# Performance work log

Hardware: AMD Instinct MI355X
Metric: run time of the kernel (lower is better)

Reference implementation:

```python
import math
import jax, jax.numpy as jnp
from jax import lax
import numpy as np

D_MODEL = 1024
BATCH = 4
SEQ = 4096
DEPTH = 2

GRID_W = 64
CTX_LEN = 256
N_MOD = 9
D_FF = 2816
EPS = 1e-6
ROPE_BASE = 10000.0
RET_WIDTH = D_MODEL // 2
RET_HEADS = 4
RET_HEAD_DIM = RET_WIDTH // RET_HEADS
RET_CHUNK = 128
S5_WIDTH = D_MODEL - RET_WIDTH
S5_GROUP = 16
S5_GROUPS = S5_WIDTH // S5_GROUP
S5_STATE = 64
S5_DT_MIN = 0.001
S5_DT_MAX = 0.1
AB_IN_WIDTH = 4 * RET_WIDTH + S5_WIDTH
NA_HEADS = 16
NA_HEAD_DIM = D_MODEL // NA_HEADS
NA_KH_MAX = 8
NA_KW = 16
NA_QBLOCK_W = 16
NA_KSPAN_W = 2 * NA_KW
NEG_INF = -1e30


def rms_norm(x, g):
    xf = x.astype(jnp.float32)
    y = xf * lax.rsqrt(jnp.mean(xf * xf, axis=-1, keepdims=True) + EPS)
    return (y * g.astype(jnp.float32)).astype(x.dtype)


def modulate(x, g, shift, scale):
    return rms_norm(x, g) * (1 + scale) + shift


def swiglu(h, w1, w2):
    a, b = jnp.split(h @ w1, 2, axis=-1)
    return (jax.nn.silu(a) * b) @ w2


def axial_rope(x, row, col):
    dh = x.shape[-1]
    half = dh // 2
    quarter = half // 2
    inv = ROPE_BASE ** (-jnp.arange(0, half, 2, dtype=jnp.float32) / half)

    def rot(xp, pos):
        ang = pos.astype(jnp.float32)[:, None] * inv[None, :]
        cos = jnp.cos(ang)[None, :, None, :].astype(x.dtype)
        sin = jnp.sin(ang)[None, :, None, :].astype(x.dtype)
        x1, x2 = xp[..., :quarter], xp[..., quarter:]
        return jnp.concatenate([x1 * cos - x2 * sin, x2 * cos + x1 * sin], axis=-1)

    return jnp.concatenate([rot(x[..., :half], row), rot(x[..., half:], col)], axis=-1)


def retention_scan(q, k, v, log_gamma, s0):
    B, H, L, dk = q.shape
    dv = v.shape[-1]
    C = RET_CHUNK
    N = L // C
    qc = q.reshape(B, H, N, C, dk)
    kc = k.reshape(B, H, N, C, dk)
    vc = v.reshape(B, H, N, C, dv)
    pos = jnp.arange(C, dtype=jnp.float32)
    lg = log_gamma[:, None]
    diff = pos[:, None] - pos[None, :]
    dmask = jnp.where(diff >= 0, jnp.exp(lg[:, :, None] * jnp.maximum(diff, 0.0)), 0.0)
    inner = jnp.einsum('bhnid,bhnjd->bhnij', qc, kc) * dmask[None, :, None]
    o_inner = jnp.einsum('bhnij,bhnje->bhnie', inner, vc)
    k_w = jnp.exp(lg * (C - 1 - pos))
    kv = jnp.einsum('bhnjd,bhnje->nbhde', kc * k_w[None, :, None, :, None], vc)
    chunk_decay = jnp.exp(log_gamma * C)[None, :, None, None]

    def step(s, kv_n):
        return chunk_decay * s + kv_n, s

    s_final, s_prev = lax.scan(step, s0, kv)
    q_w = jnp.exp(lg * (pos + 1.0))
    o_cross = jnp.einsum('bhnid,nbhde->bhnie', qc * q_w[None, :, None, :, None], s_prev)
    return (o_inner + o_cross).reshape(B, H, L, dv), s_final


def retention_mixer(q_l, k_l, v_l, g_l, q_c, k_c, v_c, g_c, decay_logit, row, col, need_ctx):
    def heads(t):
        return t.reshape(t.shape[0], t.shape[1], RET_HEADS, RET_HEAD_DIM)

    def tr(t):
        return jnp.swapaxes(t, 1, 2).astype(jnp.float32)

    kscale = RET_HEAD_DIM ** -0.5
    ql = tr(axial_rope(heads(q_l), row, col))
    kl = tr(axial_rope(heads(k_l), row, col) * kscale)
    vl = tr(heads(v_l))
    qc = tr(heads(q_c))
    kc = tr(heads(k_c) * kscale)
    vc = tr(heads(v_c))
    log_gamma = jax.nn.log_sigmoid(decay_logit.astype(jnp.float32))
    s0 = jnp.zeros((q_l.shape[0], RET_HEADS, RET_HEAD_DIM, RET_HEAD_DIM), jnp.float32)

    def flip(t):
        return jnp.flip(t, axis=2)

    oc_f, sc_f = retention_scan(qc, kc, vc, log_gamma[0], s0)
    oc_b, sc_b = retention_scan(flip(qc), flip(kc), flip(vc), log_gamma[1], s0)
    ol_f, _ = retention_scan(ql, kl, vl, log_gamma[0], sc_f)
    ol_b, _ = retention_scan(flip(ql), flip(kl), flip(vl), log_gamma[1], sc_b)

    def finish(o, g):
        o = o * lax.rsqrt(jnp.mean(o * o, axis=-1, keepdims=True) + EPS)
        Bo, Ho, Lo, do = o.shape
        o = jnp.swapaxes(o, 1, 2).reshape(Bo, Lo, Ho * do)
        return (o * jax.nn.silu(g.astype(jnp.float32))).astype(g.dtype)

    y_l = finish(ol_f + flip(ol_b), g_l)
    y_c = finish(oc_f + flip(oc_b), g_c) if need_ctx else None
    return y_l, y_c


def _ssm_combine(e1, e2):
    a1, b1 = e1
    a2, b2 = e2
    return a1 * a2, a2 * b1 + b2


def ssm_scan(lam_bar, bu):
    a = jnp.broadcast_to(lam_bar, bu.shape)
    _, xs = lax.associative_scan(_ssm_combine, (a, bu), axis=1)
    return xs


def s5_mixer(u_lat, u_ctx, lam_re, lam_im, log_dt, b_re, b_im, c_re, c_im, d_skip, glu_w, glu_b, need_ctx):
    B, L, _ = u_lat.shape
    Lc = u_ctx.shape[1]
    ul = u_lat.astype(jnp.float32).reshape(B, L, S5_GROUPS, S5_GROUP)
    uc = u_ctx.astype(jnp.float32).reshape(B, Lc, S5_GROUPS, S5_GROUP)
    dsk = d_skip.astype(jnp.float32).reshape(S5_GROUPS, S5_GROUP)
    ys_l = dsk * ul
    ys_c = dsk * uc
    for direction in range(2):
        lam = lax.complex(jnp.minimum(lam_re[direction].astype(jnp.float32), -1e-4),
                          lam_im[direction].astype(jnp.float32))
        dt = jnp.exp(log_dt[direction].astype(jnp.float32))[:, None]
        lam_bar = jnp.exp(lam * dt)
        b_bar = ((lam_bar - 1.0) / lam)[..., None] * lax.complex(
            b_re[direction].astype(jnp.float32), b_im[direction].astype(jnp.float32))
        c_mat = lax.complex(c_re[direction].astype(jnp.float32), c_im[direction].astype(jnp.float32))
        if direction == 0:
            order = lambda t: t
        else:
            order = lambda t: jnp.flip(t, axis=1)
        bu_c = jnp.einsum('gpk,blgk->blgp', b_bar, order(uc).astype(jnp.complex64))
        x_c = ssm_scan(lam_bar, bu_c)
        bu_l = jnp.einsum('gpk,blgk->blgp', b_bar, order(ul).astype(jnp.complex64))
        bu_l = bu_l.at[:, 0].add(lam_bar * x_c[:, -1])
        x_l = ssm_scan(lam_bar, bu_l)
        ys_l = ys_l + order(jnp.einsum('gkp,blgp->blgk', c_mat, x_l).real)
        if need_ctx:
            ys_c = ys_c + order(jnp.einsum('gkp,blgp->blgk', c_mat, x_c).real)

    def glu(y, Ly):
        y = jax.nn.gelu(y.reshape(B, Ly, S5_WIDTH))
        y = y * jax.nn.sigmoid(y @ glu_w.astype(jnp.float32) + glu_b.astype(jnp.float32))
        return y.astype(u_lat.dtype)

    y_l = glu(ys_l, L)
    y_c = glu(ys_c, Lc) if need_ctx else None
    return y_l, y_c


def ab_mixer(h_lat, h_ctx, w_in, w_out, decay_logit, lam_re, lam_im, log_dt, b_re, b_im,
             c_re, c_im, d_skip, glu_w, glu_b, row, col, need_ctx):
    cuts = [RET_WIDTH, 2 * RET_WIDTH, 3 * RET_WIDTH, 4 * RET_WIDTH]
    ql, kl, vl, gl, ul = jnp.split(h_lat @ w_in, cuts, axis=-1)
    qc, kc, vc, gc, uc = jnp.split(h_ctx @ w_in, cuts, axis=-1)
    r_l, r_c = retention_mixer(ql, kl, vl, gl, qc, kc, vc, gc, decay_logit, row, col, need_ctx)
    s_l, s_c = s5_mixer(ul, uc, lam_re, lam_im, log_dt, b_re, b_im, c_re, c_im, d_skip, glu_w, glu_b, need_ctx)
    y_l = jnp.concatenate([r_l, s_l], axis=-1) @ w_out
    y_c = (jnp.concatenate([r_c, s_c], axis=-1) @ w_out) if need_ctx else None
    return y_l, y_c


def na_mixer(h_lat, h_ctx, w_qkv, w_o, rpb, need_ctx):
    B, S, _ = h_lat.shape
    rows = S // GRID_W
    kh = min(NA_KH_MAX, rows)
    H, dh = NA_HEADS, NA_HEAD_DIM
    scale = dh ** -0.5
    q, k, v = jnp.split(h_lat @ w_qkv, 3, axis=-1)
    qc, kc, vc = jnp.split(h_ctx @ w_qkv, 3, axis=-1)
    q_g = q.reshape(B, rows, GRID_W, H, dh) * scale
    k_g = k.reshape(B, rows, GRID_W, H, dh)
    v_g = v.reshape(B, rows, GRID_W, H, dh)
    k_c = kc.reshape(B, -1, H, dh)
    v_c = vc.reshape(B, -1, H, dh)
    n_cb = GRID_W // NA_QBLOCK_W
    row_start = jnp.clip(jnp.arange(rows) - kh // 2, 0, rows - kh)
    qcol = np.arange(GRID_W).reshape(n_cb, NA_QBLOCK_W)
    kcol0 = np.clip(np.arange(n_cb) * NA_QBLOCK_W - NA_KW // 2, 0, GRID_W - NA_KSPAN_W)
    kcol = kcol0[:, None] + np.arange(NA_KSPAN_W)
    wstart = np.clip(qcol - NA_KW // 2, 0, GRID_W - NA_KW)
    kc3 = kcol[:, None, :]
    col_valid = jnp.asarray((kc3 >= wstart[..., None]) & (kc3 < wstart[..., None] + NA_KW))
    col_rel = np.clip(kc3 - qcol[..., None], -(NA_KW - 1), NA_KW - 1) + NA_KW - 1
    bias_cols = rpb.astype(jnp.float32)[:, :, col_rel]
    n_loc = kh * NA_KSPAN_W

    def row_block(args):
        r, r0, q_r = args
        k_rows = lax.dynamic_slice_in_dim(k_g, r0, kh, axis=1)
        v_rows = lax.dynamic_slice_in_dim(v_g, r0, kh, axis=1)
        k_blk = k_rows[:, :, kcol]
        v_blk = v_rows[:, :, kcol]
        qb = q_r.reshape(B, n_cb, NA_QBLOCK_W, H, dh)
        s_loc = jnp.einsum('bjqhd,bijlhd->bhjqil', qb, k_blk).astype(jnp.float32)
        rel_r = r0 + jnp.arange(kh) - r + NA_KH_MAX - 1
        bias = jnp.moveaxis(bias_cols[:, rel_r], 1, 3)
        s_loc = jnp.where(col_valid[:, :, None, :], s_loc + bias, NEG_INF)
        s_ctx = jnp.einsum('bjqhd,bkhd->bhjqk', qb, k_c).astype(jnp.float32)
        s = jnp.concatenate([s_loc.reshape(B, H, n_cb, NA_QBLOCK_W, n_loc), s_ctx], axis=-1)
        p = jax.nn.softmax(s, axis=-1).astype(v_g.dtype)
        p_loc = p[..., :n_loc].reshape(B, H, n_cb, NA_QBLOCK_W, kh, NA_KSPAN_W)
        p_ctx = p[..., n_loc:]
        o = (jnp.einsum('bhjqil,bijlhd->bjqhd', p_loc, v_blk)
             + jnp.einsum('bhjqk,bkhd->bjqhd', p_ctx, v_c))
        return o.reshape(B, GRID_W, H * dh)

    o = lax.map(row_block, (jnp.arange(rows), row_start, jnp.moveaxis(q_g, 1, 0)))
    y_l = jnp.moveaxis(o, 0, 1).reshape(B, S, H * dh) @ w_o
    y_c = None
    if need_ctx:
        q_cc = qc.reshape(B, -1, H, dh) * scale
        s = jnp.einsum('bqhd,bkhd->bhqk', q_cc, k_c).astype(jnp.float32)
# ... rest of the reference not shown
```

## Files before the change

kernel.hip:

```cpp
#include <hip/hip_runtime.h>
#include <hip/hip_cooperative_groups.h>
#include <cstdio>
#include <cstdint>
namespace cg = cooperative_groups;

constexpr int DM = 1024, NB = 4, SEQ = 4096, CTXL = 256, FF = 2816, NMOD = 9;
constexpr int ML = NB * SEQ, MC = NB * CTXL, MT = ML + MC;
constexpr int MODW = NMOD * DM;
constexpr float EPS = 1e-6f;

namespace pg8 {
#define PG8_LAS __attribute__((address_space(3)))
typedef unsigned short bf16_t;
typedef short bf16x8 __attribute__((ext_vector_type(8)));
typedef float f32x4 __attribute__((ext_vector_type(4)));
typedef unsigned u32x4 __attribute__((ext_vector_type(4)));
constexpr int BM = 256, BK = 64, HALF = 128, HTB = HALF * BK * 2  , STAGE_BYTES = 8 * HTB, NXCD = 8, WGM = 8;

__host__ __device__ __forceinline__ int lds_byte(int r, int c) { const int st = (r >> 4) * 2 + (c >> 5), rr = r & 15, cc = c & 31, ob = rr * 64 + cc * 2; return st * 1024 + (ob ^ (((ob >> 9) & 1) << 5)); }
__host__ __device__ __forceinline__ void stage_rc(int b, int& R, int& C) { const int st = b / 1024, sb = b % 1024, swz = sb ^ (((sb >> 9) & 1) << 5); R = (st >> 1) * 16 + swz / 64; C = (st & 1) * 32 + (swz % 64) / 2; }
__host__ __device__ __forceinline__ int perm32(int rho) { const int n = rho >> 4, i = rho & 15; return 8 * (i >> 2) + 4 * n + (i & 3); }

struct Unit { int pm, pn, k0, nt, split, which; };
struct Gemm { const bf16_t* A; const bf16_t* Bt; int M, N, K; const bf16_t* A2; const bf16_t* Bt2; };

struct StaticOrder {
    int nM, nN, nwg, G, c, ntk;
    __host__ __device__ void init(int M, int N, int G_, int c_, int K_ = 0) { nM = M / BM; nN = N / BM; nwg = nM * nN; G = G_; c = c_; ntk = K_ / BK; }
    __host__ __device__ bool next(int i, Unit& u) const {
        const long L = (long)i * G + c; if (L >= nwg) return false;
        int wgid = (int)L; { const int q = nwg / NXCD, r = nwg % NXCD, xcd = wgid % NXCD, off = wgid / NXCD; wgid = (xcd < r ? xcd * (q + 1) : r * (q + 1) + (xcd - r) * q) + off; }
        const int nig = WGM * nN, gid = wgid / nig, fm = gid * WGM, gsz = (nM - fm) < WGM ? (nM - fm) : WGM;
        u.pm = fm + ((wgid % nig) % gsz); u.pn = (wgid % nig) / gsz; u.k0 = 0; u.nt = ntk; u.split = 0; u.which = 0; return true;
    }
    __device__ __forceinline__ void a_ready(const Unit&) const {}
    __device__ __forceinline__ void done(const Unit&) const {}
};

struct SplitCtxOrder {
    StaticOrder lat; int nN, nsplit, ntp, npieces, G, c;
    __host__ __device__ void init(int MLAT, int MCTX, int N, int K, int G_, int c_, int nsplit_) { lat.init(MLAT, N, G_, c_, K); nN = N / BM; nsplit = nsplit_; ntp = (K / BK) / nsplit_; npieces = (MCTX / BM) * nN * nsplit_; G = G_; c = c_; }
    __host__ __device__ bool next(int i, Unit& u) const {
        const long L = (long)i * G + c;
        if (L < lat.nwg) return lat.next(i, u);
        const int q = (int)(L - lat.nwg); if (q >= npieces) return false;
        const int ks = q % nsplit, t = q / nsplit; u.pn = t % nN; u.pm = lat.nM + t / nN; u.k0 = ks * ntp; u.nt = ntp; u.split = 1; u.which = 0; return true;
    }
    __device__ __forceinline__ void a_ready(const Unit&) const {}
    __device__ __forceinline__ void done(const Unit&) const {}
};

struct QkVtOrder {
    int G, c, ntk; static constexpr int NLATQK = (ML / BM) * 8, NCTXK = (MC / BM) * 4, NVT = 4 * (MT / BM);
    __host__ __device__ void init(int K, int G_, int c_) { G = G_; c = c_; ntk = K / BK; }
    __host__ __device__ bool next(int i, Unit& u) const {
        long L = (long)i * G + c; if (L >= NLATQK + NCTXK + NVT) return false;
        u.k0 = 0; u.nt = ntk; u.split = 0;
        if (L < NLATQK) { u.which = 0; u.pm = (int)(L >> 3); u.pn = (int)(L & 7); return true; } L -= NLATQK;
        if (L < NVT) { u.which = 1; u.pm = (int)(L & 3); u.pn = (int)(L >> 2); return true; } L -= NVT;
        u.which = 0; u.pm = ML / BM + (int)(L >> 2); u.pn = 4 + (int)(L & 3); return true;
    }
    __device__ __forceinline__ void a_ready(const Unit&) const {}
    __device__ __forceinline__ void done(const Unit&) const {}
};

__device__ __forceinline__ unsigned cvt_pk_bf16(float lo, float hi) { unsigned r; asm volatile("v_cvt_pk_bf16_f32 %0, %1, %2" : "=v"(r) : "v"(lo), "v"(hi)); return r; }
__device__ __forceinline__ float bf_lo(unsigned w) { return __uint_as_float(w << 16); }
__device__ __forceinline__ float bf_hi(unsigned w) { return __uint_as_float(w & 0xffff0000u); }
__device__ __forceinline__ float fsilu(float a) { return a * __builtin_amdgcn_rcpf(1.0f + __expf(-a)); }
__device__ __forceinline__ float fsigmoid(float a) { return __builtin_amdgcn_rcpf(1.0f + __expf(-a)); }

__device__ __forceinline__ void wt_store16(const void* base, unsigned off, u32x4 v) {
    const __amdgpu_buffer_rsrc_t rs = __builtin_amdgcn_make_buffer_rsrc((void*)base, 0, 0x7fffffff, 0x00020000);
    __builtin_amdgcn_raw_buffer_store_b128(v, rs, off, 0, 16);
}
struct EpiSwiglu {
    static constexpr bool PERM = true, AFTER_DRAIN = false;
    bf16_t* O; int ldo;
    __device__ __forceinline__ void operator()(const f32x4 (&acc)[2][2][4][2], const Unit& u, int wr, int wc, int fr, int fq) const {
        const int row0 = u.pm * BM + wr * 64 + fr, col0 = u.pn * HALF + wc * 32 + 8 * fq;
#pragma unroll
        for (int ai = 0; ai < 2; ++ai)
#pragma unroll
            for (int m = 0; m < 4; ++m) {
                bf16_t* rowp = O + (size_t)(row0 + ai * HALF + m * 16) * ldo + col0;
                float h[8];
#pragma unroll
                for (int n = 0; n < 2; ++n)
#pragma unroll
                    for (int i = 0; i < 4; ++i) { const float a = acc[ai][0][m][n][i], b = acc[ai][1][m][n][i]; h[4 * n + i] = fsilu(a) * b; }
                u32x4 w; w.x = cvt_pk_bf16(h[0], h[1]); w.y = cvt_pk_bf16(h[2], h[3]); w.z = cvt_pk_bf16(h[4], h[5]); w.w = cvt_pk_bf16(h[6], h[7]);
                *(u32x4*)rowp = w;
            }
    }
};

struct EpiResid {
// ... 680 lines not shown
            const bf16x8 ka = *(const LAS bf16x8*)(lds + 32768 + off_b(ja, 4 * ks + g)), kb = *(const LAS bf16x8*)(lds + 32768 + off_b(ja + 4, 4 * ks + g));
            sa = MFMA16(ka, qf[ks], sa); sb = MFMA16(kb, qf[ks], sb);
        }
        f32x4 pa, pb;
#pragma unroll
        for (int r = 0; r < 4; ++r) {
            const int j0 = 32 * jt + 8 * g + r, d0 = iq - j0, d1 = d0 - 4;
            const float w0 = (d0 >= 0 ? __builtin_amdgcn_exp2f(l2f * (float)d0) : 0.f) + (d0 <= 0 ? __builtin_amdgcn_exp2f(-l2b * (float)d0) : 0.f);
            const float w1 = (d1 >= 0 ? __builtin_amdgcn_exp2f(l2f * (float)d1) : 0.f) + (d1 <= 0 ? __builtin_amdgcn_exp2f(-l2b * (float)d1) : 0.f);
            pa[r] = sa[r] * w0; pb[r] = sb[r] * w1;
        }
        const bf16x8 pf = pack8(pa, pb);
#pragma unroll
        for (int c = 0; c < 8; ++c) { const bf16x8 vf = tr_frag(lds, lane, c, jt); acco[c] = MFMA16(pf, vf, acco[c]); }
    }
    float ff[4], fb[4];
#pragma unroll
    for (int r = 0; r < 4; ++r) { const int i = 16 * wave + 4 * g + r; ff[r] = __builtin_amdgcn_exp2f(l2f * (float)(i + 1)); fb[r] = __builtin_amdgcn_exp2f(l2b * (float)(128 - i)); }
    float ss[4] = {0.f, 0.f, 0.f, 0.f};
#pragma unroll
    for (int c = 0; c < 8; ++c) {
        f32x4 t1 = (f32x4){0.f, 0.f, 0.f, 0.f}, t2 = t1;
#pragma unroll
        for (int ks = 0; ks < 4; ++ks) {
            const unsigned o = off_b(16 * c + fr, 4 * ks + g);
            t1 = MFMA16(qf[ks], *(const LAS bf16x8*)(lds + 65536 + o), t1); t2 = MFMA16(qf[ks], *(const LAS bf16x8*)(lds + 98304 + o), t2);
        }
#pragma unroll
        for (int r = 0; r < 4; ++r) { const float o = acco[c][r] + ff[r] * t1[r] + fb[r] * t2[r]; acco[c][r] = o; ss[r] = fmaf(o, o, ss[r]); }
    }
#pragma unroll
    for (int r = 0; r < 4; ++r) { float v = ss[r]; v += __shfl_xor(v, 1); v += __shfl_xor(v, 2); v += __shfl_xor(v, 4); v += __shfl_xor(v, 8); ss[r] = rsqrtf(v * (1.0f / 128.0f) + EPS); }
    __syncthreads();
    LAS unsigned short* ost = (LAS unsigned short*)(lds + 32768 + wave * 4096);
#pragma unroll
    for (int r = 0; r < 4; ++r)
#pragma unroll
        for (int c = 0; c < 8; ++c) ost[(4 * g + r) * 128 + 16 * c + fr] = (unsigned short)f2bf(acco[c][r] * ss[r]);
    asm volatile("s_waitcnt lgkmcnt(0)" ::: "memory");
    bf16* YM = (bf16*)(a->ws + WS_XN);
#pragma unroll
    for (int it = 0; it < 4; ++it) {
        const int n = lane + 64 * it, rr = n >> 4, ch = n & 15; const size_t row = (size_t)(row0 + 16 * wave + rr);
        const v4u ov = *(const LAS v4u*)(ost + rr * 128 + 8 * ch), gv = *(const v4u*)(QKVG + row * 2048 + 1536 + 128 * h + 8 * ch);
        v4u y;
        y.x = cvtpk(blo(ov.x) * pg8::fsilu(blo(gv.x)), bhi(ov.x) * pg8::fsilu(bhi(gv.x))); y.y = cvtpk(blo(ov.y) * pg8::fsilu(blo(gv.y)), bhi(ov.y) * pg8::fsilu(bhi(gv.y)));
        y.z = cvtpk(blo(ov.z) * pg8::fsilu(blo(gv.z)), bhi(ov.z) * pg8::fsilu(bhi(gv.z))); y.w = cvtpk(blo(ov.w) * pg8::fsilu(blo(gv.w)), bhi(ov.w) * pg8::fsilu(bhi(gv.w)));
        *(v4u*)(YM + row * DM + 128 * h + 8 * ch) = y;
    }
    __syncthreads();
}

__device__ __forceinline__ int s5_row0(int b, int c) { return c < 4 ? ML + b * CTXL + 64 * c : b * SEQ + 64 * (c - 4); }
constexpr int S5_WLDS = 12288;

__device__ __forceinline__ void s5_bu_block(const bf16x8 (&bbm)[8], const bf16* urow  , LAS unsigned char* bu, int fr, int gq) {
    bf16x8 uf = (bf16x8){0, 0, 0, 0, 0, 0, 0, 0};
    if (gq < 2) uf = *(const bf16x8*)urow;
#pragma unroll
    for (int j = 0; j < 8; ++j) {
        const f32x4 d = MFMA16(bbm[j], uf, ((f32x4){0.f, 0.f, 0.f, 0.f}));
        *(LAS v2u*)(bu + fr * 256 + (((2 * j + (gq >> 1)) ^ fr) * 16) + (gq & 1) * 8) = (v2u){cvtpk(d[0], d[1]), cvtpk(d[2], d[3])};
    }
    asm volatile("s_waitcnt lgkmcnt(0)" ::: "memory");
}
#define S5_BUREAD(tl_) ({ const unsigned w_ = *(const LAS unsigned*)(bu + (tl_) * 256 + (((p >> 2) ^ (tl_)) * 16) + (p & 3) * 4); (f32x2){blo(w_), bhi(w_)}; })
#define S5_UPD(bu_)  { const f32x2 xs_ = (f32x2){xv.y, xv.x}; xv = lrr * xv + (lmi * xs_ + (bu_)); }

__device__ __forceinline__ void s1_unit(KArgs a, LAS unsigned char* wl, int wu, int lane) {
    const int c = wu % 68, bgd = wu / 68, dir = bgd & 1, g = (bgd >> 1) & 31, b = bgd >> 6, dg = dir * 32 + g, p = lane, fr = lane & 15, gq = lane >> 4;
    LAS unsigned char* bu = wl;
    const f32x2 lb = ((const f32x2*)(a->ws + WS_LB))[dg * 64 + p]; const f32x2 lrr = (f32x2){lb.x, lb.x}, lmi = (f32x2){-lb.y, lb.y};
    bf16x8 bbm[8];
#pragma unroll
    for (int j = 0; j < 8; ++j) { bbm[j] = (bf16x8){0, 0, 0, 0, 0, 0, 0, 0}; if (gq < 2) bbm[j] = *(const bf16x8*)((const bf16*)(a->ws + WS_BBM) + ((size_t)dg * 128 + 16 * j + fr) * 16 + 8 * gq); }
    const bf16* ub = (const bf16*)(a->ws + WS_U) + (size_t)(s5_row0(b, c) + fr) * 512 + 16 * g + 8 * (gq & 1);
    f32x2 xv = (f32x2){0.f, 0.f};
    for (int blk = 0; blk < 4; ++blk) {
        const int tb = dir ? 3 - blk : blk;
        s5_bu_block(bbm, ub + (size_t)(16 * tb) * 512, bu, fr, gq);
        if (dir == 0) {
#pragma unroll
            for (int tl = 0; tl < 16; ++tl) { const f32x2 bv = S5_BUREAD(tl); S5_UPD(bv) }
        } else {
#pragma unroll
            for (int tl = 15; tl >= 0; --tl) { const f32x2 bv = S5_BUREAD(tl); S5_UPD(bv) }
        }
        asm volatile("s_waitcnt lgkmcnt(0)" ::: "memory");
    }
    ((f32x2*)(a->ws + WS_SF))[(size_t)wu * 64 + p] = xv;
}
__device__ __forceinline__ void s2_items(KArgs a, int G) {
    const int gtid = blockIdx.x * NTHREADS + opaque_tid(), GT = G * NTHREADS;
    for (int idx = gtid; idx < 4 * 32 * 2 * 64; idx += GT) {
        const int p = idx & 63, bgd = idx >> 6, dir = bgd & 1, g = (bgd >> 1) & 31, dg = dir * 32 + g;
        const f32x2 lt = ((const f32x2*)(a->ws + WS_LBT))[dg * 64 + p];
        f32x2* base = (f32x2*)(a->ws + WS_SF) + (size_t)bgd * 68 * 64 + p;
        const long step = dir == 0 ? 64 : -64;
        f32x2* q0 = base + (dir == 0 ? 0 : 3 * 64); f32x2* q4 = base + (dir == 0 ? 4 * 64 : 67 * 64);
        float cr = 0.f, ci = 0.f;
        f32x2* pl = q0; f32x2* ps = q0;
#pragma unroll
        for (int hb = 0; hb < 2; ++hb) {
            f32x2 v[34];
#pragma unroll
            for (int j = 0; j < 34; ++j) { if (34 * hb + j == 4) pl = q4; v[j] = *pl; pl += step; asm volatile("" : "+v"(pl)); }
#pragma unroll
            for (int j = 0; j < 34; ++j) { if (34 * hb + j == 4) ps = q4; *ps = (f32x2){cr, ci}; ps += step; asm volatile("" : "+v"(ps));
                const float nr = fmaf(lt.x, cr, fmaf(-lt.y, ci, v[j].x)), ni = fmaf(lt.x, ci, fmaf(lt.y, cr, v[j].y)); cr = nr; ci = ni; }
        }
    }
}
__device__ __forceinline__ void s3_unit(KArgs a, LAS unsigned char* wl, int wu, int lane) {
    const int c = wu % 68, bg = wu / 68, g = bg & 31, b = bg >> 5, p = lane, fr = lane & 15, gq = lane >> 4;
    LAS unsigned char* bu = wl; LAS unsigned char* xs = wl + 4096;
    const int rowbase = s5_row0(b, c);
    const bf16* ub = (const bf16*)(a->ws + WS_U) + (size_t)(rowbase + fr) * 512 + 16 * g + 8 * (gq & 1);
    f32x4 acc[4];
#pragma unroll
    for (int i = 0; i < 4; ++i) acc[i] = (f32x4){0.f, 0.f, 0.f, 0.f};
#pragma unroll
    for (int dir = 0; dir < 2; ++dir) {
        const int dg = dir * 32 + g;
        const f32x2 lb = ((const f32x2*)(a->ws + WS_LB))[dg * 64 + p]; const f32x2 lrr = (f32x2){lb.x, lb.x}, lmi = (f32x2){-lb.y, lb.y};
        bf16x8 bbm[8];
#pragma unroll
        for (int j = 0; j < 8; ++j) { bbm[j] = (bf16x8){0, 0, 0, 0, 0, 0, 0, 0}; if (gq < 2) bbm[j] = *(const bf16x8*)((const bf16*)(a->ws + WS_BBM) + ((size_t)dg * 128 + 16 * j + fr) * 16 + 8 * gq); }
        bf16x8 cm[4];
#pragma unroll
        for (int ks = 0; ks < 4; ++ks) cm[ks] = *(const bf16x8*)((const bf16*)(a->ws + WS_CM) + (size_t)(dg * 16 + fr) * 128 + 32 * ks + 8 * gq);
        f32x2 xv = ((const f32x2*)(a->ws + WS_SF))[((size_t)((b * 32 + g) * 2 + dir) * 68 + c) * 64 + p];
#pragma unroll
        for (int half = 0; half < 2; ++half) {
            const int hs = dir ? 1 - half : half;
#pragma unroll
            for (int q = 0; q < 2; ++q) {
                const int tq = dir ? 1 - q : q;
                s5_bu_block(bbm, ub + (size_t)(32 * hs + 16 * tq) * 512, bu, fr, gq);
#define S5_XST(tl_) *(LAS unsigned*)(xs + (16 * tq + (tl_)) * 256 + (((p >> 2) ^ (tl_)) * 16) + (p & 3) * 4) = cvtpk(xv.x, xv.y);
                if (dir == 0) {
#pragma unroll
                    for (int tl = 0; tl < 16; ++tl) { const f32x2 bv = S5_BUREAD(tl); S5_UPD(bv) S5_XST(tl) }
                } else {
#pragma unroll
                    for (int tl = 15; tl >= 0; --tl) { const f32x2 bv = S5_BUREAD(tl); S5_UPD(bv) S5_XST(tl) }
                }
#undef S5_XST
                asm volatile("s_waitcnt lgkmcnt(0)" ::: "memory");
            }
#pragma unroll
            for (int th = 0; th < 2; ++th) {
                const int row = 16 * th + fr;
                f32x4 d = acc[2 * hs + th];
#pragma unroll
                for (int ks = 0; ks < 4; ++ks) { const bf16x8 xf = *(const LAS bf16x8*)(xs + row * 256 + (((4 * ks + gq) ^ (row & 15)) * 16)); d = MFMA16(cm[ks], xf, d); }
                acc[2 * hs + th] = d;
            }
            asm volatile("s_waitcnt lgkmcnt(0)" ::: "memory");
        }
    }
    const f32x4 dsk = *(const f32x4*)(a->in[I_S5D] + 16 * g + 4 * gq);
    bf16* YS = (bf16*)(a->ws + WS_YS);
#pragma unroll
    for (int T4 = 0; T4 < 4; ++T4) {
        const int t = 16 * T4 + fr; const v2u uw = *(const v2u*)((const bf16*)(a->ws + WS_U) + (size_t)(rowbase + t) * 512 + 16 * g + 4 * gq);
        const f32x4 y = acc[T4] + dsk * (f32x4){blo(uw.x), bhi(uw.x), blo(uw.y), bhi(uw.y)};
        *(v2u*)(YS + (size_t)(rowbase + t) * 512 + 16 * g + 4 * gq) = (v2u){cvtpk(gelu_tanh(y[0]), gelu_tanh(y[1])), cvtpk(gelu_tanh(y[2]), gelu_tanh(y[3]))};
    }
}

constexpr int NA_KSTR = 144, NA_VSTR = 976, NA_VCSTR = 528;
constexpr int NA_VOFF = 480 * NA_KSTR;
constexpr int NA_VCOFF = 256 * NA_KSTR;
constexpr int NA_RPBOFF = NA_VOFF + 64 * NA_VSTR;
__device__ __forceinline__ void na_unit(KArgs a, LAS unsigned char* lds, int unit) {
    const int tid = opaque_tid(), lane = tid & 63, wave = __builtin_amdgcn_readfirstlane(tid >> 6);
    const int rb = unit & 7, cb = (unit >> 3) & 3, h = (unit >> 5) & 15, b = unit >> 9, fr = lane & 15, g = lane >> 4;
    const bf16* QK = (const bf16*)(a->ws + WS_QK); const bf16* VT = (const bf16*)(a->ws + WS_VT); bf16* AO = (bf16*)(a->ws + WS_XN);
    const int kcol0 = min(max(16 * cb - 8, 0), 32);
    const int Rlo = min(max(8 * rb - 4, 0), 56), nrows = min(max(8 * rb + 3, 0), 56) + 8 - Rlo;
    const int r = 8 * rb + wave, r0 = min(max(r - 4, 0), 56);
    {
        const bf16* kg = QK + (size_t)(b * SEQ + Rlo * 64 + kcol0) * 2048 + 1024 + 64 * h;
        { v4u t[8]; const int lim = nrows * 256;
#pragma unroll
          for (int it = 0; it < 8; ++it) { const int n = tid + NTHREADS * it, key = n >> 3, ch = n & 7, kr = key >> 5, co = key & 31; if (n < lim) t[it] = *(const v4u*)(kg + (size_t)(kr * 64 + co) * 2048 + 8 * ch); }
#pragma unroll
          for (int it = 0; it < 8; ++it) { const int n = tid + NTHREADS * it, key = n >> 3, ch = n & 7; if (n < lim) *(LAS v4u*)(lds + key * NA_KSTR + ch * 16) = t[it]; } }
        const bf16* vg = VT + (size_t)(64 * h) * MT + b * SEQ + Rlo * 64 + kcol0;
        { v4u t[8];
#pragma unroll
          for (int it = 0; it < 8; ++it) { const int n = tid + NTHREADS * it, d = n / 60, rem = n - d * 60, kr = rem >> 2, c4 = rem & 3; if (n < 64 * 60 && kr < nrows) t[it] = *(const v4u*)(vg + (size_t)d * MT + kr * 64 + 8 * c4); }
#pragma unroll
          for (int it = 0; it < 8; ++it) { const int n = tid + NTHREADS * it, d = n / 60, rem = n - d * 60, kr = rem >> 2, c4 = rem & 3; if (n < 64 * 60 && kr < nrows) *(LAS v4u*)(lds + NA_VOFF + d * NA_VSTR + (kr * 32 + 8 * c4) * 2) = t[it]; } }
    }
    const int tq0 = b * SEQ + r * 64 + 16 * cb;
    const bf16* qb = QK + (size_t)tq0 * 2048 + 64 * h;
    const unsigned qoff = (unsigned)(fr * 2048 + 8 * g);
    bf16x8 qf[2]; qf[0] = *(const bf16x8*)(qb + qoff); qf[1] = *(const bf16x8*)(qb + qoff + 32);
    const int koffl = (8 * (fr >> 2) + (fr & 3)) * NA_KSTR + 16 * g;
    const int cq = 16 * cb + fr, ws = min(max(cq - 8, 0), 48);
    const int vbase = kcol0 + 8 * g - ws, ibase = kcol0 + 8 * g - cq + 15;
    LAS float* rpbl = (LAS float*)(lds + NA_RPBOFF);
    if (tid < 15 * 31) rpbl[tid] = a->in[I_RPB][(size_t)h * 15 * 31 + tid];
    f32x4 o[4];
#pragma unroll
    for (int dt = 0; dt < 4; ++dt) o[dt] = (f32x4){0.f, 0.f, 0.f, 0.f};
    float mrun = -1e30f, lsum = 0.f;
    __syncthreads();
#pragma unroll 1
    for (int half = 0; half < 2; ++half) {
        if (half == 1) {
// ... 44 lines not shown
            mrun = mnew; lsum *= resc;
#pragma unroll
            for (int dt = 0; dt < 4; ++dt) o[dt] = o[dt] * resc;
            const float mneg = -mnew * 1.4426950408889634f;
            float ls = 0.f;
#pragma unroll
            for (int ii = 0; ii < 4; ++ii)
#pragma unroll
                for (int t = 0; t < 2; ++t)
#pragma unroll
                    for (int rr = 0; rr < 4; ++rr) { const float pv = __builtin_amdgcn_exp2f(fmaf(sc[ii][t][rr], 1.4426950408889634f, mneg)); sc[ii][t][rr] = pv; ls += pv; }
            lsum += ls;
#pragma unroll
            for (int ii = 0; ii < 4; ++ii) {
                const bf16x8 pf = pack8(sc[ii][0], sc[ii][1]);
#pragma unroll
                for (int dt = 0; dt < 4; ++dt) o[dt] = MFMA16(*(const LAS bf16x8*)(vl + dt * vstr16 + (4 * qt + ii) * 64), pf, o[dt]);
            }
        }
    }
    lsum += __shfl_xor(lsum, 16); lsum += __shfl_xor(lsum, 32);
    const float rl = 1.0f / lsum;
    bf16* ob = AO + (size_t)tq0 * DM + 64 * h;
#pragma unroll
    for (int dt = 0; dt < 4; ++dt)
        *(v2u*)(ob + (unsigned)(fr * DM + 16 * dt + 4 * g)) = (v2u){cvtpk(o[dt][0] * rl, o[dt][1] * rl), cvtpk(o[dt][2] * rl, o[dt][3] * rl)};
    __syncthreads();
}

#ifndef STAGE
#define STAGE 6
#endif
#define GSYNC() xcd_barrier(bar)
#ifndef REP_A
#define REP_A 1
#endif
#ifndef REP_B
#define REP_B 1
#endif
#ifndef REP_MODE
#define REP_MODE 0
#endif
#ifndef REP_G1
#define REP_G1 1
#endif
#ifndef REP_G2
#define REP_G2 1
#endif
#ifndef REP_P0
#define REP_P0 1
#endif
#ifndef REP_NORM
#define REP_NORM 1
#endif
#ifndef REP_N
#define REP_N 1
#endif

__device__ __forceinline__ int s_deal(int c, int j, int G, int nS, int n_lo) {
    if (G != 256) { const int v = c + j * G; return v < nS ? v : -1; }
    if (c < 32) return j < n_lo ? c * n_lo + j : -1;
    const int v = 32 * n_lo + (c - 32) + 224 * j; return v < nS ? v : -1;
}
template <class Epi>
__device__ __forceinline__ void run_gemm(LAS unsigned char* lds, const bf16* A, const bf16* Bt, int M, int N, int K, int G, const Epi& E) {
    pg8::Gemm g{A, Bt, M, N, K, A, Bt}; pg8::StaticOrder S; S.init(M, N, G, (int)blockIdx.x, K);
    pg8::gemm_phase<Epi, pg8::StaticOrder, true, true>(lds, g, S, E);
}
template <class Epi>
__device__ __forceinline__ void run_gemm_splitctx(LAS unsigned char* lds, const bf16* A, const bf16* Bt, int N, int K, int nsplit, int G, const Epi& E) {
    pg8::Gemm g{A, Bt, MT, N, K, A, Bt}; pg8::SplitCtxOrder S; S.init(ML, MC, N, K, G, (int)blockIdx.x, nsplit);
    pg8::gemm_phase<Epi, pg8::SplitCtxOrder, true, true>(lds, g, S, E);
}

__device__ __forceinline__ void ffn_block(KArgs a, LAS unsigned char* lds, const XcdBarrier& bar, int G, int layer, int f, const float* rin_lat, const float* rin_ctx, int nrows, const float* part_in, int npart_in) {
    const float* MODL = (const float*)(a->ws + WS_MOD) + (size_t)layer * 5 * MODW;
    float* hl = a->out; float* hc = (float*)(a->ws + WS_HCTX);
    bf16* XN = (bf16*)(a->ws + WS_XN); bf16* HID = (bf16*)(a->ws + WS_HID);
    const bf16* W1b = (const bf16*)(a->ws + WS_W1) + (size_t)(layer * 2 + f) * 2 * FF * DM;
    const bf16* W2b = (const bf16*)(a->ws + WS_W2) + (size_t)(layer * 2 + f) * DM * FF;
    for (int rep = 1; rep < REP_NORM; ++rep) { norm_phase(rin_lat, rin_ctx, XN, a->in[I_NORMG] + (size_t)(layer * 3 + (f ? 2 : 0)) * DM, MODL, f ? 6 : 0, nrows, G, nullptr, 0, hc); GSYNC(); }
    norm_phase(rin_lat, rin_ctx, XN, a->in[I_NORMG] + (size_t)(layer * 3 + (f ? 2 : 0)) * DM, MODL, f ? 6 : 0, nrows, G, part_in, npart_in, hc);
    GSYNC();
    for (int rep = 0; rep < REP_G1; ++rep) {
    { pg8::EpiSwiglu E{HID, FF}; run_gemm(lds, XN, W1b, nrows, 2 * FF, DM, G, E); }
    GSYNC(); }
    for (int rep = 0; rep < REP_G2; ++rep) {
    { pg8::EpiResid E{rin_lat, rin_ctx, hl, hc, MODL + (f ? 8 : 2) * DM, (float*)(a->ws + WS_PARTF), rep == REP_G2 - 1 ? 0.5f : 0.0f};
      if (nrows == MT) run_gemm_splitctx(lds, HID, W2b, DM, FF, 11, G, E); else run_gemm(lds, HID, W2b, nrows, DM, FF, G, E); }
    GSYNC(); }
}

__global__ void __launch_bounds__(NTHREADS, 2) fwd_megakernel(Args a_unused) {
#define a kargs()
    extern __shared__ __attribute__((aligned(16))) unsigned char lds_raw[];
    LAS unsigned char* lds = (LAS unsigned char*)lds_raw;
    const int G = gridDim.x;
#define LANEWAVE() const int tid = opaque_tid(), lane = tid & 63, wave = __builtin_amdgcn_readfirstlane(tid >> 6)
#define hl (a->out)
#define hc ((float*)(a->ws + WS_HCTX))
#define XN ((bf16*)(a->ws + WS_XN))
#define MOD0 ((const float*)(a->ws + WS_MOD))
#define MOD1 (MOD0 + 5 * MODW)

    if (threadIdx.x < 8) ((LAS unsigned*)(lds + BARLDS_OFF))[threadIdx.x] = 0u;
    __syncthreads();
    const XcdBarrier bar = xcd_barrier_post((unsigned*)(a->ws + WS_BAR), (volatile LAS unsigned*)(lds + BARLDS_OFF));

#ifndef REP_P0_PARTS
#define REP_P0_PARTS 7
#endif
    for (int rep = 1; rep < REP_P0; ++rep) { p0_prologue(a, lds, G, REP_P0_PARTS); __syncthreads(); }
    p0_prologue(a, lds, G);
    xcd_barrier_census(bar);
    GSYNC();

    if (STAGE == 0) {
        const int gtid = blockIdx.x * NTHREADS + opaque_tid(), GT = G * NTHREADS;
        for (int i = gtid; i < ML * DM / 4; i += GT) ((f32x4*)hl)[i] = ((const f32x4*)a->in[I_X])[i];
        GSYNC();
    }
    if (STAGE >= 1) ffn_block(a, lds, bar, G, 0, 0, a->in[I_X], hc, MT, nullptr, 0);
    if (STAGE >= 2) {
        norm_phase(hl, hc, XN, a->in[I_NORMG] + 1 * DM, MOD0, 3, MT, G, (const float*)(a->ws + WS_PARTF), 11, hc);
        GSYNC();
        { pg8::EpiWin E{(bf16*)(a->ws + WS_QKVG), (bf16*)(a->ws + WS_U), (const float*)(a->ws + WS_ROPE)}; run_gemm(lds, XN, (const bf16*)(a->ws + WS_WIN), MT, 2560, DM, G, E); }
        GSYNC();
        for (int rep = 0; rep < REP_A; ++rep) {
        { LANEWAVE(); if (!(rep > 0 && REP_MODE == 2)) for (int u = blockIdx.x; u < 544; u += G) r1_unit(a, lds, u);
          if (!(rep > 0 && REP_MODE == 1)) for (int j = 0; ; ++j) { const int v = s_deal((int)blockIdx.x, j, G, 2176, 5); if (v < 0) break; s1_unit(a, lds + wave * S5_WLDS, v * 8 + wave, lane); } }
        GSYNC(); }
        r2_items(a, G); s2_items(a, G);
        GSYNC();
        for (int rep = 0; rep < REP_B; ++rep) {
        { LANEWAVE(); if (!(rep > 0 && REP_MODE == 2)) for (int u = blockIdx.x; u < 544; u += G) r3_unit(a, lds, u);
          if (!(rep > 0 && REP_MODE == 1)) for (int j = 0; ; ++j) { const int v = s_deal((int)blockIdx.x, j, G, 1088, 3); if (v < 0) break; s3_unit(a, lds + wave * S5_WLDS, v * 8 + wave, lane); } }
        GSYNC(); }
        { pg8::EpiGlu E{(const bf16*)(a->ws + WS_YS), XN, a->in[I_GLUB]}; run_gemm(lds, (const bf16*)(a->ws + WS_YS), (const bf16*)(a->ws + WS_GLU), MT, 512, 512, G, E); }
        GSYNC();
        { pg8::EpiResid E{hl, hc, hl, hc, MOD0 + 5 * DM, (float*)(a->ws + WS_PARTM), 1.0f}; run_gemm_splitctx(lds, XN, (const bf16*)(a->ws + WS_WOUT), DM, DM, 8, G, E); }
        GSYNC();
    }
    if (STAGE >= 3) ffn_block(a, lds, bar, G, 0, 1, hl, hc, MT, (const float*)(a->ws + WS_PARTM), 8);
    if (STAGE >= 4) ffn_block(a, lds, bar, G, 1, 0, hl, hc, MT, (const float*)(a->ws + WS_PARTF), 11);
    if (STAGE >= 5) {
        norm_phase(hl, hc, XN, a->in[I_NORMG] + 4 * DM, MOD1, 3, MT, G, (const float*)(a->ws + WS_PARTF), 11, hc);
        GSYNC();
        { pg8::EpiQkVt E{(bf16*)(a->ws + WS_QK), (bf16*)(a->ws + WS_VT)};
          pg8::Gemm g{XN, (const bf16*)(a->ws + WS_WQKV), MT, 2048, DM, (const bf16*)(a->ws + WS_WQKV) + (size_t)2048 * DM, XN};
          pg8::QkVtOrder S; S.init(DM, G, (int)blockIdx.x);
          pg8::gemm_phase<pg8::EpiQkVt, pg8::QkVtOrder, true, true>(lds, g, S, E); }
        GSYNC();
        for (int rep = 0; rep < REP_N; ++rep) {
        for (int u = blockIdx.x; u < 2048; u += G) na_unit(a, lds, u);
        GSYNC(); }
        { pg8::EpiResid E{hl, hc, hl, hc, MOD1 + 5 * DM, nullptr, 1.0f}; run_gemm(lds, XN, (const bf16*)(a->ws + WS_WO), ML, DM, DM, G, E); }
        GSYNC();
    }
    if (STAGE >= 6) ffn_block(a, lds, bar, G, 1, 1, hl, hc, ML, nullptr, 0);
    final_norm_phase(a->out, a->in[I_FINALG], G);
#undef a
#undef hl
#undef hc
#undef XN
#undef MOD0
#undef MOD1
}

extern "C" void kernel_launch(void* const* d_in, const int* in_sizes, int n_in, void* d_out, int out_size, void* d_ws, size_t ws_size, hipStream_t stream) {
    static int grid = 0;
    if (grid == 0) {
        if (n_in != 26 || out_size != ML * DM || ws_size < WS_END) { fprintf(stderr, "kernel_launch: unexpected problem (n_in %d, out %d, ws %zu)\n", n_in, out_size, ws_size); grid = -1; return; }
        int dev = 0, cus = 0, per_cu = 0;
        if (hipGetDevice(&dev) != hipSuccess || hipDeviceGetAttribute(&cus, hipDeviceAttributeMultiprocessorCount, dev) != hipSuccess) { grid = -1; return; }
        if (hipFuncSetAttribute((const void*)fwd_megakernel, hipFuncAttributeMaxDynamicSharedMemorySize, LDS_BYTES) != hipSuccess) { fprintf(stderr, "kernel_launch: hipFuncSetAttribute failed\n"); grid = -1; return; }
        if (hipOccupancyMaxActiveBlocksPerMultiprocessor(&per_cu, (const void*)fwd_megakernel, NTHREADS, LDS_BYTES) != hipSuccess || per_cu < 1) { fprintf(stderr, "kernel_launch: occupancy query failed (%d)\n", per_cu); (void)hipGetLastError(); grid = -1; return; }
        grid = cus * per_cu;
    }
    if (grid < 0) return;
    if (hipMemsetAsync((char*)d_ws + WS_BAR, 0, 16384, stream) != hipSuccess) { fprintf(stderr, "kernel_launch: memset failed\n"); return; }
    Args a{};
    for (int i = 0; i < 26; ++i) a.in[i] = (const float*)d_in[i];
    a.out = (float*)d_out; a.ws = (unsigned char*)d_ws; a.probe = 0; a.pad = 0;
    void* args[] = {&a};
    hipError_t e = hipLaunchCooperativeKernel((const void*)fwd_megakernel, dim3(grid), dim3(NTHREADS), args, LDS_BYTES, stream);
    if (e != hipSuccess) fprintf(stderr, "kernel_launch: cooperative launch failed: %s (grid %d)\n", hipGetErrorString(e), grid);
}
```

Measured before the change: 2.013 ms.

## Fuse S5 forward and backward scans per wave and reorder split-ctx units

```diff
diff --git a/kernel.hip b/kernel.hip
--- a/kernel.hip
+++ b/kernel.hip
@@ -41,8 +41,9 @@
     StaticOrder lat; int nN, nsplit, ntp, npieces, G, c;
     __host__ __device__ void init(int MLAT, int MCTX, int N, int K, int G_, int c_, int nsplit_) { lat.init(MLAT, N, G_, c_, K); nN = N / BM; nsplit = nsplit_; ntp = (K / BK) / nsplit_; npieces = (MCTX / BM) * nN * nsplit_; G = G_; c = c_; }
     __host__ __device__ bool next(int i, Unit& u) const {
-        const long L = (long)i * G + c;
-        if (L < lat.nwg) return lat.next(i, u);
+        int ii = i; if (lat.nwg == G && c < 128 && c < npieces && i < 2) ii = 1 - i;
+        const long L = (long)ii * G + c;
+        if (L < lat.nwg) { StaticOrder t = lat; return t.next(ii, u); }
         const int q = (int)(L - lat.nwg); if (q >= npieces) return false;
         const int ks = q % nsplit, t = q / nsplit; u.pn = t % nN; u.pm = lat.nM + t / nN; u.k0 = ks * ntp; u.nt = ntp; u.split = 1; u.which = 0; return true;
     }
@@ -829,11 +830,9 @@
 }
 
 __device__ __forceinline__ int s5_row0(int b, int c) { return c < 4 ? ML + b * CTXL + 64 * c : b * SEQ + 64 * (c - 4); }
-constexpr int S5_WLDS = 12288;
-
-__device__ __forceinline__ void s5_bu_block(const bf16x8 (&bbm)[8], const bf16* urow  , LAS unsigned char* bu, int fr, int gq) {
-    bf16x8 uf = (bf16x8){0, 0, 0, 0, 0, 0, 0, 0};
-    if (gq < 2) uf = *(const bf16x8*)urow;
+constexpr int S5_WLDS = 16384;
+
+__device__ __forceinline__ void s5_bu_block(const bf16x8 (&bbm)[8], const bf16x8 uf  , LAS unsigned char* bu, int fr, int gq) {
 #pragma unroll
     for (int j = 0; j < 8; ++j) {
         const f32x4 d = MFMA16(bbm[j], uf, ((f32x4){0.f, 0.f, 0.f, 0.f}));
@@ -845,27 +844,34 @@
 #define S5_UPD(bu_)  { const f32x2 xs_ = (f32x2){xv.y, xv.x}; xv = lrr * xv + (lmi * xs_ + (bu_)); }
 
 __device__ __forceinline__ void s1_unit(KArgs a, LAS unsigned char* wl, int wu, int lane) {
-    const int c = wu % 68, bgd = wu / 68, dir = bgd & 1, g = (bgd >> 1) & 31, b = bgd >> 6, dg = dir * 32 + g, p = lane, fr = lane & 15, gq = lane >> 4;
-    LAS unsigned char* bu = wl;
-    const f32x2 lb = ((const f32x2*)(a->ws + WS_LB))[dg * 64 + p]; const f32x2 lrr = (f32x2){lb.x, lb.x}, lmi = (f32x2){-lb.y, lb.y};
-    bf16x8 bbm[8];
-#pragma unroll
-    for (int j = 0; j < 8; ++j) { bbm[j] = (bf16x8){0, 0, 0, 0, 0, 0, 0, 0}; if (gq < 2) bbm[j] = *(const bf16x8*)((const bf16*)(a->ws + WS_BBM) + ((size_t)dg * 128 + 16 * j + fr) * 16 + 8 * gq); }
+    const int c = wu % 68, bg = wu / 68, g = bg & 31, b = bg >> 5, p = lane, fr = lane & 15, gq = lane >> 4;
+    LAS unsigned char* bu0 = wl; LAS unsigned char* bu1 = wl + 4096;
+    const f32x2 lb0 = ((const f32x2*)(a->ws + WS_LB))[g * 64 + p], lb1 = ((const f32x2*)(a->ws + WS_LB))[(32 + g) * 64 + p];
+    const f32x2 lrr0 = (f32x2){lb0.x, lb0.x}, lmi0 = (f32x2){-lb0.y, lb0.y}, lrr1 = (f32x2){lb1.x, lb1.x}, lmi1 = (f32x2){-lb1.y, lb1.y};
+    bf16x8 bbm0[8], bbm1[8];
+#pragma unroll
+    for (int j = 0; j < 8; ++j) { bbm0[j] = (bf16x8){0, 0, 0, 0, 0, 0, 0, 0}; bbm1[j] = bbm0[j];
+        if (gq < 2) { bbm0[j] = *(const bf16x8*)((const bf16*)(a->ws + WS_BBM) + ((size_t)g * 128 + 16 * j + fr) * 16 + 8 * gq);
+                      bbm1[j] = *(const bf16x8*)((const bf16*)(a->ws + WS_BBM) + ((size_t)(32 + g) * 128 + 16 * j + fr) * 16 + 8 * gq); } }
     const bf16* ub = (const bf16*)(a->ws + WS_U) + (size_t)(s5_row0(b, c) + fr) * 512 + 16 * g + 8 * (gq & 1);
-    f32x2 xv = (f32x2){0.f, 0.f};
+    bf16x8 uf[4];
+#pragma unroll
+    for (int t4 = 0; t4 < 4; ++t4) { uf[t4] = (bf16x8){0, 0, 0, 0, 0, 0, 0, 0}; if (gq < 2) uf[t4] = *(const bf16x8*)(ub + (size_t)(16 * t4) * 512); }
+    f32x2 xv0 = (f32x2){0.f, 0.f}, xv1 = xv0;
+#pragma unroll
     for (int blk = 0; blk < 4; ++blk) {
-        const int tb = dir ? 3 - blk : blk;
-        s5_bu_block(bbm, ub + (size_t)(16 * tb) * 512, bu, fr, gq);
-        if (dir == 0) {
-#pragma unroll
-            for (int tl = 0; tl < 16; ++tl) { const f32x2 bv = S5_BUREAD(tl); S5_UPD(bv) }
-        } else {
-#pragma unroll
-            for (int tl = 15; tl >= 0; --tl) { const f32x2 bv = S5_BUREAD(tl); S5_UPD(bv) }
+        s5_bu_block(bbm0, uf[blk], bu0, fr, gq);
+        s5_bu_block(bbm1, uf[3 - blk], bu1, fr, gq);
+#pragma unroll
+        for (int i = 0; i < 16; ++i) {
+            const unsigned w0 = *(const LAS unsigned*)(bu0 + i * 256 + (((p >> 2) ^ i) * 16) + (p & 3) * 4), w1 = *(const LAS unsigned*)(bu1 + (15 - i) * 256 + (((p >> 2) ^ (15 - i)) * 16) + (p & 3) * 4);
+            { const f32x2 xs_ = (f32x2){xv0.y, xv0.x}; xv0 = lrr0 * xv0 + (lmi0 * xs_ + (f32x2){blo(w0), bhi(w0)}); }
+            { const f32x2 xs_ = (f32x2){xv1.y, xv1.x}; xv1 = lrr1 * xv1 + (lmi1 * xs_ + (f32x2){blo(w1), bhi(w1)}); }
         }
         asm volatile("s_waitcnt lgkmcnt(0)" ::: "memory");
     }
-    ((f32x2*)(a->ws + WS_SF))[(size_t)wu * 64 + p] = xv;
+    ((f32x2*)(a->ws + WS_SF))[((size_t)((b * 32 + g) * 2 + 0) * 68 + c) * 64 + p] = xv0;
+    ((f32x2*)(a->ws + WS_SF))[((size_t)((b * 32 + g) * 2 + 1) * 68 + c) * 64 + p] = xv1;
 }
 __device__ __forceinline__ void s2_items(KArgs a, int G) {
     const int gtid = blockIdx.x * NTHREADS + opaque_tid(), GT = G * NTHREADS;
@@ -890,51 +896,48 @@
 }
 __device__ __forceinline__ void s3_unit(KArgs a, LAS unsigned char* wl, int wu, int lane) {
     const int c = wu % 68, bg = wu / 68, g = bg & 31, b = bg >> 5, p = lane, fr = lane & 15, gq = lane >> 4;
-    LAS unsigned char* bu = wl; LAS unsigned char* xs = wl + 4096;
+    LAS unsigned char* bu0 = wl; LAS unsigned char* bu1 = wl + 4096; LAS unsigned char* xs0 = wl + 8192; LAS unsigned char* xs1 = wl + 12288;
     const int rowbase = s5_row0(b, c);
+    const f32x2 lb0 = ((const f32x2*)(a->ws + WS_LB))[g * 64 + p], lb1 = ((const f32x2*)(a->ws + WS_LB))[(32 + g) * 64 + p];
+    const f32x2 lrr0 = (f32x2){lb0.x, lb0.x}, lmi0 = (f32x2){-lb0.y, lb0.y}, lrr1 = (f32x2){lb1.x, lb1.x}, lmi1 = (f32x2){-lb1.y, lb1.y};
+    bf16x8 bbm0[8], bbm1[8], cm0[4], cm1[4];
+#pragma unroll
+    for (int j = 0; j < 8; ++j) { bbm0[j] = (bf16x8){0, 0, 0, 0, 0, 0, 0, 0}; bbm1[j] = bbm0[j];
+        if (gq < 2) { bbm0[j] = *(const bf16x8*)((const bf16*)(a->ws + WS_BBM) + ((size_t)g * 128 + 16 * j + fr) * 16 + 8 * gq);
+                      bbm1[j] = *(const bf16x8*)((const bf16*)(a->ws + WS_BBM) + ((size_t)(32 + g) * 128 + 16 * j + fr) * 16 + 8 * gq); } }
+#pragma unroll
+    for (int ks = 0; ks < 4; ++ks) { cm0[ks] = *(const bf16x8*)((const bf16*)(a->ws + WS_CM) + (size_t)(g * 16 + fr) * 128 + 32 * ks + 8 * gq);
+                                     cm1[ks] = *(const bf16x8*)((const bf16*)(a->ws + WS_CM) + (size_t)((32 + g) * 16 + fr) * 128 + 32 * ks + 8 * gq); }
     const bf16* ub = (const bf16*)(a->ws + WS_U) + (size_t)(rowbase + fr) * 512 + 16 * g + 8 * (gq & 1);
+    bf16x8 uf[4];
+#pragma unroll
+    for (int t4 = 0; t4 < 4; ++t4) { uf[t4] = (bf16x8){0, 0, 0, 0, 0, 0, 0, 0}; if (gq < 2) uf[t4] = *(const bf16x8*)(ub + (size_t)(16 * t4) * 512); }
+    f32x2 xv0 = ((const f32x2*)(a->ws + WS_SF))[((size_t)((b * 32 + g) * 2 + 0) * 68 + c) * 64 + p];
+    f32x2 xv1 = ((const f32x2*)(a->ws + WS_SF))[((size_t)((b * 32 + g) * 2 + 1) * 68 + c) * 64 + p];
     f32x4 acc[4];
 #pragma unroll
     for (int i = 0; i < 4; ++i) acc[i] = (f32x4){0.f, 0.f, 0.f, 0.f};
 #pragma unroll
-    for (int dir = 0; dir < 2; ++dir) {
-        const int dg = dir * 32 + g;
-        const f32x2 lb = ((const f32x2*)(a->ws + WS_LB))[dg * 64 + p]; const f32x2 lrr = (f32x2){lb.x, lb.x}, lmi = (f32x2){-lb.y, lb.y};
-        bf16x8 bbm[8];
-#pragma unroll
-        for (int j = 0; j < 8; ++j) { bbm[j] = (bf16x8){0, 0, 0, 0, 0, 0, 0, 0}; if (gq < 2) bbm[j] = *(const bf16x8*)((const bf16*)(a->ws + WS_BBM) + ((size_t)dg * 128 + 16 * j + fr) * 16 + 8 * gq); }
-        bf16x8 cm[4];
-#pragma unroll
-        for (int ks = 0; ks < 4; ++ks) cm[ks] = *(const bf16x8*)((const bf16*)(a->ws + WS_CM) + (size_t)(dg * 16 + fr) * 128 + 32 * ks + 8 * gq);
-        f32x2 xv = ((const f32x2*)(a->ws + WS_SF))[((size_t)((b * 32 + g) * 2 + dir) * 68 + c) * 64 + p];
-#pragma unroll
-        for (int half = 0; half < 2; ++half) {
-            const int hs = dir ? 1 - half : half;
-#pragma unroll
-            for (int q = 0; q < 2; ++q) {
-                const int tq = dir ? 1 - q : q;
-                s5_bu_block(bbm, ub + (size_t)(32 * hs + 16 * tq) * 512, bu, fr, gq);
-#define S5_XST(tl_) *(LAS unsigned*)(xs + (16 * tq + (tl_)) * 256 + (((p >> 2) ^ (tl_)) * 16) + (p & 3) * 4) = cvtpk(xv.x, xv.y);
-                if (dir == 0) {
-#pragma unroll
-                    for (int tl = 0; tl < 16; ++tl) { const f32x2 bv = S5_BUREAD(tl); S5_UPD(bv) S5_XST(tl) }
-                } else {
-#pragma unroll
-                    for (int tl = 15; tl >= 0; --tl) { const f32x2 bv = S5_BUREAD(tl); S5_UPD(bv) S5_XST(tl) }
-                }
-#undef S5_XST
-                asm volatile("s_waitcnt lgkmcnt(0)" ::: "memory");
-            }
-#pragma unroll
-            for (int th = 0; th < 2; ++th) {
-                const int row = 16 * th + fr;
-                f32x4 d = acc[2 * hs + th];
-#pragma unroll
-                for (int ks = 0; ks < 4; ++ks) { const bf16x8 xf = *(const LAS bf16x8*)(xs + row * 256 + (((4 * ks + gq) ^ (row & 15)) * 16)); d = MFMA16(cm[ks], xf, d); }
-                acc[2 * hs + th] = d;
-            }
-            asm volatile("s_waitcnt lgkmcnt(0)" ::: "memory");
-        }
+    for (int blk = 0; blk < 4; ++blk) {
+        s5_bu_block(bbm0, uf[blk], bu0, fr, gq);
+        s5_bu_block(bbm1, uf[3 - blk], bu1, fr, gq);
+#pragma unroll
+        for (int i = 0; i < 16; ++i) {
+            const int i1 = 15 - i;
+            const unsigned o0 = i * 256 + (((p >> 2) ^ i) * 16) + (p & 3) * 4, o1 = i1 * 256 + (((p >> 2) ^ i1) * 16) + (p & 3) * 4;
+            const unsigned w0 = *(const LAS unsigned*)(bu0 + o0), w1 = *(const LAS unsigned*)(bu1 + o1);
+            { const f32x2 xs_ = (f32x2){xv0.y, xv0.x}; xv0 = lrr0 * xv0 + (lmi0 * xs_ + (f32x2){blo(w0), bhi(w0)}); }
+            { const f32x2 xs_ = (f32x2){xv1.y, xv1.x}; xv1 = lrr1 * xv1 + (lmi1 * xs_ + (f32x2){blo(w1), bhi(w1)}); }
+            *(LAS unsigned*)(xs0 + o0) = cvtpk(xv0.x, xv0.y); *(LAS unsigned*)(xs1 + o1) = cvtpk(xv1.x, xv1.y);
+        }
+        asm volatile("s_waitcnt lgkmcnt(0)" ::: "memory");
+        f32x4 d0 = acc[blk], d1 = acc[3 - blk];
+        if (blk == 3 - blk) { }
+#pragma unroll
+        for (int ks = 0; ks < 4; ++ks) { const unsigned xo = fr * 256 + (((4 * ks + gq) ^ fr) * 16);
+            d0 = MFMA16(cm0[ks], *(const LAS bf16x8*)(xs0 + xo), d0); d1 = MFMA16(cm1[ks], *(const LAS bf16x8*)(xs1 + xo), d1); }
+        acc[blk] = d0; acc[3 - blk] = d1;
+        asm volatile("s_waitcnt lgkmcnt(0)" ::: "memory");
     }
     const f32x4 dsk = *(const f32x4*)(a->in[I_S5D] + 16 * g + 4 * gq);
     bf16* YS = (bf16*)(a->ws + WS_YS);
@@ -1085,6 +1088,21 @@
 #endif
 #ifndef REP_NORM
 #define REP_NORM 1
+#endif
+#ifndef REP_WIN
+#define REP_WIN 1
+#endif
+#ifndef REP_GLU
+#define REP_GLU 1
+#endif
+#ifndef REP_QKVT
+#define REP_QKVT 1
+#endif
+#ifndef REP_WOUT
+#define REP_WOUT 1
+#endif
+#ifndef REP_WO
+#define REP_WO 1
 #endif
 #ifndef REP_N
 #define REP_N 1
@@ -1157,11 +1175,12 @@
     if (STAGE >= 2) {
         norm_phase(hl, hc, XN, a->in[I_NORMG] + 1 * DM, MOD0, 3, MT, G, (const float*)(a->ws + WS_PARTF), 11, hc);
         GSYNC();
+        for (int rep = 0; rep < REP_WIN; ++rep) {
         { pg8::EpiWin E{(bf16*)(a->ws + WS_QKVG), (bf16*)(a->ws + WS_U), (const float*)(a->ws + WS_ROPE)}; run_gemm(lds, XN, (const bf16*)(a->ws + WS_WIN), MT, 2560, DM, G, E); }
-        GSYNC();
+        GSYNC(); }
         for (int rep = 0; rep < REP_A; ++rep) {
         { LANEWAVE(); if (!(rep > 0 && REP_MODE == 2)) for (int u = blockIdx.x; u < 544; u += G) r1_unit(a, lds, u);
-          if (!(rep > 0 && REP_MODE == 1)) for (int j = 0; ; ++j) { const int v = s_deal((int)blockIdx.x, j, G, 2176, 5); if (v < 0) break; s1_unit(a, lds + wave * S5_WLDS, v * 8 + wave, lane); } }
+          if (!(rep > 0 && REP_MODE == 1)) for (int j = 0; ; ++j) { const int v = s_deal((int)blockIdx.x, j, G, 1088, 3); if (v < 0) break; s1_unit(a, lds + wave * S5_WLDS, v * 8 + wave, lane); } }
         GSYNC(); }
         r2_items(a, G); s2_items(a, G);
         GSYNC();
@@ -1169,26 +1188,30 @@
         { LANEWAVE(); if (!(rep > 0 && REP_MODE == 2)) for (int u = blockIdx.x; u < 544; u += G) r3_unit(a, lds, u);
           if (!(rep > 0 && REP_MODE == 1)) for (int j = 0; ; ++j) { const int v = s_deal((int)blockIdx.x, j, G, 1088, 3); if (v < 0) break; s3_unit(a, lds + wave * S5_WLDS, v * 8 + wave, lane); } }
         GSYNC(); }
+        for (int rep = 0; rep < REP_GLU; ++rep) {
         { pg8::EpiGlu E{(const bf16*)(a->ws + WS_YS), XN, a->in[I_GLUB]}; run_gemm(lds, (const bf16*)(a->ws + WS_YS), (const bf16*)(a->ws + WS_GLU), MT, 512, 512, G, E); }
-        GSYNC();
-        { pg8::EpiResid E{hl, hc, hl, hc, MOD0 + 5 * DM, (float*)(a->ws + WS_PARTM), 1.0f}; run_gemm_splitctx(lds, XN, (const bf16*)(a->ws + WS_WOUT), DM, DM, 8, G, E); }
-        GSYNC();
+        GSYNC(); }
+        for (int rep = 0; rep < REP_WOUT; ++rep) {
+        { pg8::EpiResid E{hl, hc, hl, hc, MOD0 + 5 * DM, (float*)(a->ws + WS_PARTM), rep == REP_WOUT - 1 ? 1.0f : 0.0f}; run_gemm_splitctx(lds, XN, (const bf16*)(a->ws + WS_WOUT), DM, DM, 8, G, E); }
+        GSYNC(); }
     }
     if (STAGE >= 3) ffn_block(a, lds, bar, G, 0, 1, hl, hc, MT, (const float*)(a->ws + WS_PARTM), 8);
     if (STAGE >= 4) ffn_block(a, lds, bar, G, 1, 0, hl, hc, MT, (const float*)(a->ws + WS_PARTF), 11);
     if (STAGE >= 5) {
         norm_phase(hl, hc, XN, a->in[I_NORMG] + 4 * DM, MOD1, 3, MT, G, (const float*)(a->ws + WS_PARTF), 11, hc);
         GSYNC();
+        for (int rep = 0; rep < REP_QKVT; ++rep) {
         { pg8::EpiQkVt E{(bf16*)(a->ws + WS_QK), (bf16*)(a->ws + WS_VT)};
           pg8::Gemm g{XN, (const bf16*)(a->ws + WS_WQKV), MT, 2048, DM, (const bf16*)(a->ws + WS_WQKV) + (size_t)2048 * DM, XN};
           pg8::QkVtOrder S; S.init(DM, G, (int)blockIdx.x);
           pg8::gemm_phase<pg8::EpiQkVt, pg8::QkVtOrder, true, true>(lds, g, S, E); }
-        GSYNC();
+        GSYNC(); }
         for (int rep = 0; rep < REP_N; ++rep) {
         for (int u = blockIdx.x; u < 2048; u += G) na_unit(a, lds, u);
         GSYNC(); }
-        { pg8::EpiResid E{hl, hc, hl, hc, MOD1 + 5 * DM, nullptr, 1.0f}; run_gemm(lds, XN, (const bf16*)(a->ws + WS_WO), ML, DM, DM, G, E); }
-        GSYNC();
+        for (int rep = 0; rep < REP_WO; ++rep) {
+        { pg8::EpiResid E{hl, hc, hl, hc, MOD1 + 5 * DM, nullptr, rep == REP_WO - 1 ? 1.0f : 0.0f}; run_gemm(lds, XN, (const bf16*)(a->ws + WS_WO), ML, DM, DM, G, E); }
+        GSYNC(); }
     }
     if (STAGE >= 6) ffn_block(a, lds, bar, G, 1, 1, hl, hc, ML, nullptr, 0);
     final_norm_phase(a->out, a->in[I_FINALG], G);
```

After: 2.003 ms. About the same (-0.5%).
